# Kernel optimization log

Hardware: AMD Instinct MI355X
Metric: run time of the kernel (lower is better)

## Reference

```python
"""Hybrid diffusion / flow-matching backbone: DEPTH layers of a parallel-head-group trunk.

Each layer has two sub-layers, both with sandwich RMSNorm and adaLN modulation:
  1. token mixing: ONE combined input projection whose columns are split into
     (a) a grouped-query attention head group (per-head RMS-normalised q/k, 2-D axial
         rotary over the latent grid, bidirectional, swept in 128-query blocks) and
     (b) an FNet Fourier head group (real part of the 2-D DFT over (positions,
         group channels) per channel group, then a per-group linear map);
     each group output is RMS-normalised, the groups are concatenated, and ONE
     output projection maps back to D_MODEL.
  2. channel mixing: gated MLP with a centred width-3 depthwise convolution over
     positions on the gate branch before GELU (ConvGLU / MixFFN style).
Context tokens form an un-noised prefix that runs through the SAME weights,
modulated by c_ctx instead of c; they read only context tokens, latent tokens
read all context tokens plus all latent tokens.

Inputs:  x (BATCH, SEQ, D_MODEL), c (BATCH, D_MODEL), ctx (BATCH, CTX_LEN, D_MODEL),
         c_ctx (D_MODEL,), plus per-layer stacked weights (leading axis DEPTH).
Output:  latent stream (BATCH, SEQ, D_MODEL).
"""
import jax, jax.numpy as jnp
from jax import lax

D_MODEL = 2048
BATCH = 8
SEQ = 2048
DEPTH = 2

GRID_W = 64
CTX_LEN = 256
MIX_WIDTH = D_MODEL
ATTN_WIDTH = MIX_WIDTH // 2
FOURIER_WIDTH = MIX_WIDTH - ATTN_WIDTH
HEAD_DIM = 128
N_Q_HEADS = ATTN_WIDTH // HEAD_DIM
N_KV_HEADS = max(1, N_Q_HEADS // 4)
Q_PER_KV = N_Q_HEADS // N_KV_HEADS
FOURIER_GROUP = 128
N_FOURIER_GROUPS = FOURIER_WIDTH // FOURIER_GROUP
FFN_DIM = ((8 * D_MODEL // 3 + 255) // 256) * 256
ROPE_THETA = 10000.0
Q_BLOCK = 128
EPS = 1e-6
N_MOD = 6
Q_END = N_Q_HEADS * HEAD_DIM
K_END = Q_END + N_KV_HEADS * HEAD_DIM
V_END = K_END + N_KV_HEADS * HEAD_DIM
IN_WIDTH = V_END + FOURIER_WIDTH


def rms_norm(x, g):
    xf = x.astype(jnp.float32)
    y = xf * lax.rsqrt(jnp.mean(xf * xf, axis=-1, keepdims=True) + EPS)
    return (y * g.astype(jnp.float32)).astype(x.dtype)


def modulate(x, g_pre, shift, scale):
    return rms_norm(x, g_pre) * (1 + scale) + shift


def rope_tables(n):
    """2-D axial rotary angles: first 32 pairs encode row, last 32 pairs encode column."""
    rows = n // GRID_W
    row = jnp.repeat(jnp.arange(rows), GRID_W).astype(jnp.float32)
    col = jnp.tile(jnp.arange(GRID_W), rows).astype(jnp.float32)
    n_pairs_axis = HEAD_DIM // 4
    freqs = ROPE_THETA ** (-jnp.arange(n_pairs_axis, dtype=jnp.float32) / n_pairs_axis)
    ang = jnp.concatenate([row[:, None] * freqs, col[:, None] * freqs], axis=-1)
    return jnp.cos(ang), jnp.sin(ang)


def apply_rope(x, cos, sin):
    """x: (B, N, ..., HEAD_DIM); adjacent channel pairs are rotated."""
    n = x.shape[1]
    bshape = (1, n) + (1,) * (x.ndim - 3) + (HEAD_DIM // 2,)
    c, s = cos.reshape(bshape), sin.reshape(bshape)
    xf = x.astype(jnp.float32).reshape(x.shape[:-1] + (HEAD_DIM // 2, 2))
    e, o = xf[..., 0], xf[..., 1]
    out = jnp.stack([e * c - o * s, e * s + o * c], axis=-1)
    return out.reshape(x.shape).astype(x.dtype)


def attend(q, k, v):
    """q: (B, Tq, KVH, G, hd); k, v: (B, Tk, KVH, hd) -> (B, Tq, KVH, G, hd)."""
    s = jnp.einsum('bqkgd,bskd->bkgqs', q, k).astype(jnp.float32) * (HEAD_DIM ** -0.5)
    p = jax.nn.softmax(s, axis=-1).astype(v.dtype)
    return jnp.einsum('bkgqs,bskd->bqkgd', p, v)


def latent_attention(q, k_lat, v_lat, k_ctx, v_ctx):
    """Latent queries attend in one softmax to all latent keys plus all context keys."""
    b, n = q.shape[:2]
    k_all = jnp.concatenate([k_lat, k_ctx], axis=1)
    v_all = jnp.concatenate([v_lat, v_ctx], axis=1)
    nb = n // Q_BLOCK
    qb = jnp.moveaxis(q.reshape((b, nb, Q_BLOCK) + q.shape[2:]), 1, 0)
    out = lax.map(lambda blk: attend(blk, k_all, v_all), qb)
    return jnp.moveaxis(out, 0, 1).reshape(b, n, ATTN_WIDTH)


def split_proj(p):
    b, t = p.shape[:2]
    q = p[..., :Q_END].reshape(b, t, N_KV_HEADS, Q_PER_KV, HEAD_DIM)
    k = p[..., Q_END:K_END].reshape(b, t, N_KV_HEADS, HEAD_DIM)
    v = p[..., K_END:V_END].reshape(b, t, N_KV_HEADS, HEAD_DIM)
    f = p[..., V_END:]
    return q, k, v, f


def fourier_mix(u, w_four):
    """u: (B, T, FOURIER_WIDTH). Real part of the 2-D DFT over (positions, group channels)."""
    b, t = u.shape[:2]
    g = u.reshape(b, t, N_FOURIER_GROUPS, FOURIER_GROUP).astype(jnp.float32)
    f = jnp.fft.fft2(g, axes=(1, 3), norm='ortho').real.astype(u.dtype)
    return jnp.einsum('btgc,gcd->btgd', f, w_four).reshape(b, t, FOURIER_WIDTH)


def merge_groups(attn_out, four_out, g_attn, g_four, w_out):
    y = jnp.concatenate([rms_norm(attn_out, g_attn), rms_norm(four_out, g_four)], axis=-1)
    return y @ w_out


def dwconv3(u, w, b):
    """Centred width-3 depthwise convolution over positions with zero padding."""
    up = jnp.pad(u, ((0, 0), (1, 1), (0, 0)))
    return up[:, :-2] * w[0] + up[:, 1:-1] * w[1] + up[:, 2:] * w[2] + b


def conv_glu(h, w_up, conv_w, conv_b, w_down):
    u = h @ w_up
    gate, val = u[..., :FFN_DIM], u[..., FFN_DIM:]
    return (jax.nn.gelu(dwconv3(gate, conv_w, conv_b)) * val) @ w_down


def setup_inputs(seed: int = 0) -> dict:
    key = jax.random.key(seed)
    ks = jax.random.split(key, 21)
    f32 = jnp.float32

    def nrm(k, shape, s):
        return s * jax.random.normal(k, shape, f32)

    def gain(k, shape):
        return 1.0 + 0.1 * jax.random.normal(k, shape, f32)

    return {
        "x": nrm(ks[0], (BATCH, SEQ, D_MODEL), 1.0),
        "c": nrm(ks[1], (BATCH, D_MODEL), 1.0),
        "ctx": nrm(ks[2], (BATCH, CTX_LEN, D_MODEL), 1.0),
        "c_ctx": nrm(ks[3], (D_MODEL,), 1.0),
        "w_mod": nrm(ks[4], (DEPTH, D_MODEL, N_MOD * D_MODEL), 0.5 * D_MODEL ** -0.5),
        "b_mod": nrm(ks[5], (DEPTH, N_MOD * D_MODEL), 0.02),
        "g_pre_mix": gain(ks[6], (DEPTH, D_MODEL)),
        "g_post_mix": gain(ks[7], (DEPTH, D_MODEL)),
        "g_pre_ffn": gain(ks[8], (DEPTH, D_MODEL)),
        "g_post_ffn": gain(ks[9], (DEPTH, D_MODEL)),
        "w_in": nrm(ks[10], (DEPTH, D_MODEL, IN_WIDTH), D_MODEL ** -0.5),
        "q_norm": gain(ks[11], (DEPTH, HEAD_DIM)),
        "k_norm": gain(ks[12], (DEPTH, HEAD_DIM)),
        "w_four": nrm(ks[13], (DEPTH, N_FOURIER_GROUPS, FOURIER_GROUP, FOURIER_GROUP), FOURIER_GROUP ** -0.5),
        "g_attn_out": gain(ks[14], (DEPTH, ATTN_WIDTH)),
        "g_four_out": gain(ks[15], (DEPTH, FOURIER_WIDTH)),
        "w_out": nrm(ks[16], (DEPTH, MIX_WIDTH, D_MODEL), MIX_WIDTH ** -0.5),
        "w_up": nrm(ks[17], (DEPTH, D_MODEL, 2 * FFN_DIM), D_MODEL ** -0.5),
        "conv_w": nrm(ks[18], (DEPTH, 3, FFN_DIM), 3 ** -0.5),
        "conv_b": nrm(ks[19], (DEPTH, FFN_DIM), 0.02),
        "w_down": nrm(ks[20], (DEPTH, FFN_DIM, D_MODEL), FFN_DIM ** -0.5),
    }


def reference(x, c, ctx, c_ctx, w_mod, b_mod, g_pre_mix, g_post_mix, g_pre_ffn, g_post_ffn,
              w_in, q_norm, k_norm, w_four, g_attn_out, g_four_out, w_out,
              w_up, conv_w, conv_b, w_down):
    b, n, d = x.shape
    ROWS = n // GRID_W
    cos, sin = rope_tables(ROWS * GRID_W)
    xc = ctx
    silu_c = jax.nn.silu(c)
    silu_cc = jax.nn.silu(c_ctx)

    for i in range(DEPTH):
        last = i == DEPTH - 1
        mod_l = (silu_c @ w_mod[i] + b_mod[i]).reshape(b, N_MOD, 1, d)
        mod_c = (silu_cc @ w_mod[i] + b_mod[i]).reshape(N_MOD, d)

        h_l = modulate(x, g_pre_mix[i], mod_l[:, 0], mod_l[:, 1])
        h_c = modulate(xc, g_pre_mix[i], mod_c[0], mod_c[1])

        q_l, k_l, v_l, f_l = split_proj(h_l @ w_in[i])
        q_l = apply_rope(rms_norm(q_l, q_norm[i]), cos, sin)
        k_l = apply_rope(rms_norm(k_l, k_norm[i]), cos, sin)

        if last:
            p_kv = h_c @ w_in[i][:, Q_END:V_END]
            k_c = rms_norm(p_kv[..., :K_END - Q_END].reshape(b, -1, N_KV_HEADS, HEAD_DIM), k_norm[i])
            v_c = p_kv[..., K_END - Q_END:].reshape(b, -1, N_KV_HEADS, HEAD_DIM)
        else:
            q_c, k_c, v_c, f_c = split_proj(h_c @ w_in[i])
            q_c = rms_norm(q_c, q_norm[i])
            k_c = rms_norm(k_c, k_norm[i])

        attn_l = latent_attention(q_l, k_l, v_l, k_c, v_c)
        four_l = fourier_mix(f_l, w_four[i])
        mix_l = merge_groups(attn_l, four_l, g_attn_out[i], g_four_out[i], w_out[i])
        x_new = x + mod_l[:, 2] * rms_norm(mix_l, g_post_mix[i])

        if not last:
            attn_c = attend(q_c, k_c, v_c).reshape(b, -1, ATTN_WIDTH)
            four_c = fourier_mix(f_c, w_four[i])
            mix_c = merge_groups(attn_c, four_c, g_attn_out[i], g_four_out[i], w_out[i])
            xc = xc + mod_c[2] * rms_norm(mix_c, g_post_mix[i])
        x = x_new

        h_l = modulate(x, g_pre_ffn[i], mod_l[:, 3], mod_l[:, 4])
        y_l = conv_glu(h_l, w_up[i], conv_w[i], conv_b[i], w_down[i])
        x = x + mod_l[:, 5] * rms_norm(y_l, g_post_ffn[i])
        if not last:
            h_c = modulate(xc, g_pre_ffn[i], mod_c[3], mod_c[4])
            y_c = conv_glu(h_c, w_up[i], conv_w[i], conv_b[i], w_down[i])
            xc = xc + mod_c[5] * rms_norm(y_c, g_post_ffn[i])

    return x
```

## Files before the change

kernel.hip:

```cpp
#include <hip/hip_runtime.h>
#include <hip/hip_bf16.h>
#include <hip/hip_cooperative_groups.h>
#include <cstdio>
#include <cstdint>
namespace cg = cooperative_groups;

constexpr int DM = 2048, NB = 8, SEQ = 2048, CTXL = 256, DEPTH = 2;
constexpr int ML = NB * SEQ, MC = NB * CTXL, MT = ML + MC;
constexpr int INW = 2560, QKVW = 1536, FFN = 5632, UPW = 2 * FFN, NMODC = 6 * DM;
constexpr int SKV = SEQ + CTXL;
constexpr float EPS = 1e-6f;
constexpr int NTHREADS = 512, NWAVES = 8;

#define LAS __attribute__((address_space(3)))
typedef unsigned short bf16_t;
typedef short bf16x8 __attribute__((ext_vector_type(8)));
typedef float f32x4 __attribute__((ext_vector_type(4)));
typedef float f32x2 __attribute__((ext_vector_type(2)));
typedef unsigned u32x4 __attribute__((ext_vector_type(4)));
typedef unsigned u32x2 __attribute__((ext_vector_type(2)));
using f32x16 = __attribute__((ext_vector_type(16))) float;
using s16x4 = __attribute__((ext_vector_type(4))) short;

constexpr size_t MiB = 1u << 20;
constexpr size_t WS_MOD = 1 * MiB;
constexpr size_t WS_MODP = 2 * MiB;
constexpr size_t WS_CWS = 16 * MiB;
constexpr size_t WS_D256 = 17 * MiB;
constexpr size_t WS_D2048 = 18 * MiB;
constexpr size_t WS_WIN = 34 * MiB;
constexpr size_t WS_WOUT = 54 * MiB;
constexpr size_t WS_WUP = 70 * MiB;
constexpr size_t WS_WDN = 158 * MiB;
constexpr size_t WS_XC = 202 * MiB;
constexpr size_t WS_H = 218 * MiB;
constexpr size_t WS_MIX = 290 * MiB;
constexpr size_t WS_R1 = 362 * MiB;
constexpr size_t WS_P = WS_R1;
constexpr size_t WS_QN = WS_R1 + 90 * MiB;
constexpr size_t WS_KALL = WS_R1 + 126 * MiB;
constexpr size_t WS_VALL = WS_R1 + 135 * MiB;
constexpr size_t WS_YTL = WS_R1 + 144 * MiB;
constexpr size_t WS_YTC = WS_R1 + 208 * MiB;
constexpr size_t WS_ATTO = WS_R1 + 216 * MiB;
constexpr size_t WS_FOURO = WS_R1 + 252 * MiB;
constexpr size_t WS_ZP = WS_R1 + 200 * MiB;
constexpr size_t WS_GV = WS_R1 + 207 * MiB;
constexpr size_t WS_VV = WS_R1 + 214 * MiB;
constexpr size_t WS_NYQ = 1 * MiB + 960 * 1024;
constexpr size_t WS_YPART = WS_R1 + 288 * MiB;
constexpr size_t WS_XS = WS_R1 + 320 * MiB;
constexpr size_t WS_END = WS_R1 + 396 * MiB;
constexpr int CWL_OFF = 131072 + 1024;
constexpr int QKP_OFF = CWL_OFF + 4096;
constexpr int LDS_BYTES = 131072 + 1024 + 4096 + 8192;

struct Params { const float* in[21]; float* out; unsigned char* ws; };
typedef const __attribute__((address_space(4))) Params* KP;

__device__ __forceinline__ unsigned cvt_pk_bf16(float lo, float hi) { unsigned r; asm volatile("v_cvt_pk_bf16_f32 %0, %1, %2" : "=v"(r) : "v"(lo), "v"(hi)); return r; }
__device__ __forceinline__ float bf_lo(unsigned w) { return __uint_as_float(w << 16); }
__device__ __forceinline__ float bf_hi(unsigned w) { return __uint_as_float(w & 0xffff0000u); }
__device__ __forceinline__ float wave_sum(float v) {
#pragma unroll
    for (int o = 1; o < 64; o <<= 1) v += __shfl_xor(v, o);
    return v;
}
__device__ __forceinline__ float gelu_tanh(float z) {
    const float t = z * (0.044715f * z * z + 1.f);
    const float e = __builtin_amdgcn_exp2f(t * (-2.f * 0.7978845608028654f * 1.4426950408889634f));
    return z * __builtin_amdgcn_rcpf(1.f + e);
}

namespace pg8 {
constexpr int BM = 256, BK = 64, HALF = 128, HTB = HALF * BK * 2, STAGE_BYTES = 8 * HTB, NXCD = 8, WGM = 8;
__device__ __forceinline__ int lds_byte(int r, int c) { const int st = (r >> 4) * 2 + (c >> 5), rr = r & 15, cc = c & 31, ob = rr * 64 + cc * 2; return st * 1024 + (ob ^ (((ob >> 9) & 1) << 5)); }
__device__ __forceinline__ void stage_rc(int b, int& R, int& C) { const int st = b / 1024, sb = b % 1024, swz = sb ^ (((sb >> 9) & 1) << 5); R = (st >> 1) * 16 + swz / 64; C = (st & 1) * 32 + (swz % 64) / 2; }
__device__ __forceinline__ int perm32(int rho) { const int n = rho >> 4, i = rho & 15; return 8 * (i >> 2) + 4 * n + (i & 3); }

struct Unit { int pm, pn, ks; };
struct Job {
    const bf16_t* A; const bf16_t* B; bf16_t* O;
    int lda, ldb, ldc, K, nM, nN;
    int ksplit; long ostride_ks;
    int amod, bdiv; long astride, bstride_m, bstride_n;
    int mode; float scale; bf16_t* O2;
    const float* cw; const float* cb; float* zp; float* gv; float* vv;
    bf16_t* qn; bf16_t* kall; bf16_t* vall;
    __device__ __forceinline__ const char* aptr(const Unit& u) const { return (const char*)(A + (size_t)(u.pm % amod) * astride + (size_t)u.ks * K); }
    __device__ __forceinline__ const char* bptr(const Unit& u) const { return (const char*)(B + (size_t)(u.pm / bdiv) * bstride_m + (size_t)u.pn * bstride_n + (size_t)u.ks * K); }
};
struct StaticOrder {
    int nM, nN, nwg, G, c;
    __device__ void init(int nM_, int nN_, int G_, int c_) { nM = nM_; nN = nN_; nwg = nM * nN; G = G_; c = c_; }
    __device__ bool next(int i, Unit& u) const {
        const long L = (long)i * G + c; if (L >= nwg) return false;
        int wgid = (int)L; { const int q = nwg / NXCD, r = nwg % NXCD, xcd = wgid % NXCD, off = wgid / NXCD; wgid = (xcd < r ? xcd * (q + 1) : r * (q + 1) + (xcd - r) * q) + off; }
        const int nig = WGM * nN, gid = wgid / nig, fm = gid * WGM, gsz = (nM - fm) < WGM ? (nM - fm) : WGM;
        u.pm = fm + ((wgid % nig) % gsz); u.pn = (wgid % nig) / gsz; u.ks = 0; return true;
    }
};

__device__ __forceinline__ void epilogue(const Job& J, const f32x4 (&acc)[2][2][4][2], const Unit& u, int wr, int wc, int fr, int fq, LAS unsigned char* lds, int upar) {
    asm volatile("" : "+v"(fr), "+v"(fq));
    const float sc = J.scale;
    if (J.mode == 0 || (J.mode == 3 && u.pn >= 6)) {
        const int row0 = u.pm * BM + wr * 64 + fr, col0 = u.pn * BM + wc * 32 + 8 * fq;
#pragma unroll
        for (int ai = 0; ai < 2; ++ai)
#pragma unroll
            for (int m = 0; m < 4; ++m) { bf16_t* rowp = J.O + (size_t)u.ks * J.ostride_ks + (size_t)(row0 + ai * HALF + m * 16) * J.ldc + col0;
#pragma unroll
                for (int bj = 0; bj < 2; ++bj) { const f32x4 v0 = acc[ai][bj][m][0] * sc, v1 = acc[ai][bj][m][1] * sc;
                    u32x4 w; w.x = cvt_pk_bf16(v0[0], v0[1]); w.y = cvt_pk_bf16(v0[2], v0[3]); w.z = cvt_pk_bf16(v1[0], v1[1]); w.w = cvt_pk_bf16(v1[2], v1[3]);
                    *(u32x4*)(rowp + bj * HALF) = w; } }
    } else if (J.mode == 3) {
        const bool lat = u.pm < 64, nrm = u.pn < 5;
        const int rl0 = wr * 64 + fr, cl = wc * 32 + 8 * fq;
        if (nrm) {
            LAS float* part = (LAS float*)(lds + QKP_OFF);
#pragma unroll
            for (int ai = 0; ai < 2; ++ai)
#pragma unroll
                for (int m = 0; m < 4; ++m)
#pragma unroll
                    for (int bj = 0; bj < 2; ++bj) { const f32x4 a = acc[ai][bj][m][0], b = acc[ai][bj][m][1];
                        float sq = (a[0] * a[0] + a[1] * a[1]) + (a[2] * a[2] + a[3] * a[3]) + (b[0] * b[0] + b[1] * b[1]) + (b[2] * b[2] + b[3] * b[3]);
                        sq += __shfl_xor(sq, 16); sq += __shfl_xor(sq, 32);
                        if (fq == 0) part[(rl0 + 128 * ai + 16 * m) * 8 + bj * 4 + wc] = sq; }
            asm volatile("s_waitcnt lgkmcnt(0)" ::: "memory"); __builtin_amdgcn_s_barrier(); asm volatile("" ::: "memory");
        }
        const LAS float* nw = (const LAS float*)(lds + CWL_OFF) + (u.pn == 4 ? 128 : 0) + cl;
        float gw[8];
        { const f32x4 a = *(const LAS f32x4*)nw, b = *(const LAS f32x4*)(nw + 4); gw[0] = a[0]; gw[1] = a[1]; gw[2] = a[2]; gw[3] = a[3]; gw[4] = b[0]; gw[5] = b[1]; gw[6] = b[2]; gw[7] = b[3]; }
        float frq[4];
#pragma unroll
        for (int i = 0; i < 4; ++i) frq[i] = __builtin_amdgcn_exp2f(-(float)((16 * wc + 4 * fq + i) & 31) * (13.287712379549449f / 32.f));
#pragma unroll
        for (int ai = 0; ai < 2; ++ai)
#pragma unroll
            for (int m = 0; m < 4; ++m) {
                const int rl = rl0 + 128 * ai + 16 * m, t = ((u.pm & 7) << 8) + rl;
                float cs[4], sn[4];
#pragma unroll
                for (int i = 0; i < 4; ++i) { cs[i] = 1.f; sn[i] = 0.f; }
                if (lat && nrm) { const float pos = (float)(wc < 2 ? (t >> 6) : (t & 63));
#pragma unroll
                    for (int i = 0; i < 4; ++i) { float rev = pos * frq[i] * 0.15915494309189535f; rev -= floorf(rev); cs[i] = __builtin_amdgcn_cosf(rev); sn[i] = __builtin_amdgcn_sinf(rev); } }
                const size_t row = (size_t)u.pm * BM + rl;
                const size_t kvrow = lat ? (size_t)(u.pm >> 3) * SKV + t : (size_t)(u.pm - 64) * SKV + SEQ + rl;
#pragma unroll
                for (int bj = 0; bj < 2; ++bj) {
                    float v[8];
#pragma unroll
                    for (int e = 0; e < 8; ++e) v[e] = acc[ai][bj][m][e >> 2][e & 3];
                    if (nrm) { const f32x4 p4 = *(const LAS f32x4*)((const LAS float*)(lds + QKP_OFF) + rl * 8 + bj * 4);
                        const float rs = __builtin_amdgcn_rsqf(((p4[0] + p4[1]) + (p4[2] + p4[3])) * (1.f / 128.f) + EPS);
#pragma unroll
                        for (int i = 0; i < 4; ++i) { const float e0 = v[2 * i] * rs * gw[2 * i], o0 = v[2 * i + 1] * rs * gw[2 * i + 1];
                            v[2 * i] = e0 * cs[i] - o0 * sn[i]; v[2 * i + 1] = e0 * sn[i] + o0 * cs[i]; } }
                    u32x4 w; w.x = cvt_pk_bf16(v[0], v[1]); w.y = cvt_pk_bf16(v[2], v[3]); w.z = cvt_pk_bf16(v[4], v[5]); w.w = cvt_pk_bf16(v[6], v[7]);
                    bf16_t* dst = u.pn < 4 ? J.qn + row * 1024 + (2 * u.pn + bj) * 128 + cl : (u.pn == 4 ? J.kall : J.vall) + kvrow * 256 + bj * 128 + cl;
                    *(u32x4*)dst = w;
                }
                __builtin_amdgcn_sched_barrier(0);
            }
    } else if (J.mode == 2) {
        const int colg = u.pn * 128 + wc * 32 + 8 * fq, rowb = u.pm * BM + wr * 128 + fr * 8;
        const LAS float* cwl = (const LAS float*)(lds + CWL_OFF + upar * 2048) + wc * 32 + 8 * fq;
        f32x2 w0[4], w1[4], w2[4], bb[4];
#pragma unroll
        for (int h = 0; h < 2; ++h) { const f32x4 a = *(const LAS f32x4*)(cwl + 4 * h), b = *(const LAS f32x4*)(cwl + 128 + 4 * h), c = *(const LAS f32x4*)(cwl + 256 + 4 * h), d = *(const LAS f32x4*)(cwl + 384 + 4 * h);
            w0[2 * h] = (f32x2){a[0], a[1]}; w0[2 * h + 1] = (f32x2){a[2], a[3]}; w1[2 * h] = (f32x2){b[0], b[1]}; w1[2 * h + 1] = (f32x2){b[2], b[3]};
            w2[2 * h] = (f32x2){c[0], c[1]}; w2[2 * h + 1] = (f32x2){c[2], c[3]}; bb[2 * h] = (f32x2){d[0], d[1]}; bb[2 * h + 1] = (f32x2){d[2], d[3]}; }
#define GP2(j, q) ((f32x2){acc[(j) >> 2][0][(j) & 3][(q) >> 1][((q) & 1) * 2], acc[(j) >> 2][0][(j) & 3][(q) >> 1][((q) & 1) * 2 + 1]})
#define VP2(j, q) ((f32x2){acc[(j) >> 2][1][(j) & 3][(q) >> 1][((q) & 1) * 2], acc[(j) >> 2][1][(j) & 3][(q) >> 1][((q) & 1) * 2 + 1]})
        f32x2 gprev[4], gnext[4];
#pragma unroll
        for (int q = 0; q < 4; ++q) {
            const f32x2 last = GP2(7, q), first = GP2(0, q);
            gprev[q].x = __uint_as_float((unsigned)__builtin_amdgcn_update_dpp(0, (int)__float_as_uint(last.x), 0x111, 0xf, 0xf, false));
            gprev[q].y = __uint_as_float((unsigned)__builtin_amdgcn_update_dpp(0, (int)__float_as_uint(last.y), 0x111, 0xf, 0xf, false));
            gnext[q].x = __uint_as_float((unsigned)__builtin_amdgcn_update_dpp(0, (int)__float_as_uint(first.x), 0x101, 0xf, 0xf, false));
            gnext[q].y = __uint_as_float((unsigned)__builtin_amdgcn_update_dpp(0, (int)__float_as_uint(first.y), 0x101, 0xf, 0xf, false));
        }
        bf16_t* orow = J.O + (size_t)rowb * FFN + colg;
#pragma unroll
        for (int j = 0; j < 8; ++j) {
            f32x2 z[4]; unsigned ow[4];
#pragma unroll
            for (int q = 0; q < 4; ++q) {
                const f32x2 gp = j == 0 ? gprev[q] : GP2(j == 0 ? 0 : j - 1, q);
                const f32x2 gn = j == 7 ? gnext[q] : GP2(j == 7 ? 7 : j + 1, q);
                z[q] = gp * w0[q] + (GP2(j, q) * w1[q] + (gn * w2[q] + bb[q]));
                const f32x2 zz = z[q], t = zz * (zz * zz * 0.044715f + 1.0f), ex = t * (-2.302208198f);
                f32x2 d; d.x = __builtin_amdgcn_exp2f(ex.x); d.y = __builtin_amdgcn_exp2f(ex.y); d = d + 1.0f;
                f32x2 r; r.x = __builtin_amdgcn_rcpf(d.x); r.y = __builtin_amdgcn_rcpf(d.y);
                const f32x2 a = zz * r * VP2(j, q);
                ow[q] = cvt_pk_bf16(a.x, a.y);
            }
            u32x4 w; w.x = ow[0]; w.y = ow[1]; w.z = ow[2]; w.w = ow[3];
            *(u32x4*)(orow + (size_t)j * FFN) = w;
            if ((j == 0 && fr == 0) || (j == 7 && fr == 15)) {
                const size_t sb = (size_t)(u.pm * 4 + wr * 2 + (j == 7 ? 1 : 0)) * FFN + colg;
                *(f32x4*)(J.zp + sb) = (f32x4){z[0].x, z[0].y, z[1].x, z[1].y}; *(f32x4*)(J.zp + sb + 4) = (f32x4){z[2].x, z[2].y, z[3].x, z[3].y};
                *(f32x4*)(J.gv + sb) = acc[j >> 2][0][j & 3][0]; *(f32x4*)(J.gv + sb + 4) = acc[j >> 2][0][j & 3][1];
                *(f32x4*)(J.vv + sb) = acc[j >> 2][1][j & 3][0]; *(f32x4*)(J.vv + sb + 4) = acc[j >> 2][1][j & 3][1];
            }
        }
#undef GP2
#undef VP2
    } else {
        const bool lat = u.pn < 64;
        const int b = lat ? (u.pn >> 3) : (u.pn - 64), tbase = lat ? (u.pn & 7) * 256 : 0;
        const int ldy = lat ? SEQ : 2 * CTXL; const size_t halfoff = lat ? (size_t)1024 * SEQ : (size_t)CTXL;
        bf16_t* base = (lat ? J.O + (size_t)(b * 2048 + u.pm * 128) * ldy : J.O2 + (size_t)(b * 1024 + u.pm * 128) * ldy) + tbase + wc * 32 + 8 * fq;
#pragma unroll
        for (int ai = 0; ai < 2; ++ai)
#pragma unroll
            for (int m = 0; m < 4; ++m) { bf16_t* rowp = base + (size_t)(wr * 64 + m * 16 + fr) * ldy + ai * halfoff;
#pragma unroll
                for (int bj = 0; bj < 2; ++bj) { const f32x4 v0 = acc[ai][bj][m][0] * sc, v1 = acc[ai][bj][m][1] * sc;
                    u32x4 w; w.x = cvt_pk_bf16(v0[0], v0[1]); w.y = cvt_pk_bf16(v0[2], v0[3]); w.z = cvt_pk_bf16(v1[0], v1[1]); w.w = cvt_pk_bf16(v1[2], v1[3]);
                    *(u32x4*)(rowp + bj * HALF) = w; } }
    }
}

__device__ __forceinline__ void gemm_phase(LAS unsigned char* lds, const Job& g, const StaticOrder& S, const int tid) {
    const int wid = __builtin_amdgcn_readfirstlane(tid >> 6), lane = tid & 63, wr = wid >> 2, wc = wid & 3, fr = lane & 15, fq = lane >> 4;
    const int K = g.K, nt = K / BK;
    unsigned voffA[2], voffB[2];
#pragma unroll
    for (int i = 0; i < 2; ++i) { int R, C; stage_rc(tid * 16 + i * 8192, R, C); const int Rb = (R & ~31) + perm32(R & 31);
        const int Ra = g.mode == 2 ? ((R >> 6) * 128 + (R & 15) * 8 + ((R >> 4) & 3)) : R;
        voffA[i] = (unsigned)(Ra * g.lda + C) * 2u; voffB[i] = (unsigned)(Rb * g.ldb + C) * 2u; }
    const size_t kstep = (size_t)(BK * 2);
    const size_t hstepA = (size_t)(g.mode == 2 ? 4 : HALF) * g.lda * 2, hstepB = (size_t)HALF * g.ldb * 2;
    const unsigned ldsw = (unsigned)wid * 1024u;
    const int aoff = lds_byte(wr * 64 + fr, fq * 8), boff = lds_byte(wc * 32 + fr, fq * 8);
#define PG8_SA(b, h) (((b) * 2 + (h)) * HTB)
#define PG8_SB(b, h) ((4 + (b) * 2 + (h)) * HTB)
#define PG8_STAGE(bufoff, gbase, voff) do { _Pragma("unroll") for (int _i = 0; _i < 2; ++_i) \
        __builtin_amdgcn_global_load_lds((const unsigned*)((const char*)(gbase) + (voff)[_i]), (LAS unsigned*)(lds + (bufoff) + ldsw + _i * 8192), 16, 0, 0); } while (0)
#define PG8_LDA(dst, b, h) do { _Pragma("unroll") for (int m = 0; m < 4; ++m) _Pragma("unroll") for (int k = 0; k < 2; ++k) dst[m][k] = *(const LAS bf16x8*)(lds + PG8_SA(b, h) + aoff + m * 2048 + k * 1024); } while (0)
#define PG8_LDB(dst, b, h) do { _Pragma("unroll") for (int n = 0; n < 2; ++n) _Pragma("unroll") for (int k = 0; k < 2; ++k) dst[n][k] = *(const LAS bf16x8*)(lds + PG8_SB(b, h) + boff + n * 2048 + k * 1024); } while (0)
#define PG8_MMA(ai, bj, At, Bt) do { __builtin_amdgcn_s_setprio(1); _Pragma("unroll") for (int m = 0; m < 4; ++m) _Pragma("unroll") for (int n = 0; n < 2; ++n) _Pragma("unroll") for (int k = 0; k < 2; ++k) \
        acc[ai][bj][m][n] = __builtin_amdgcn_mfma_f32_16x16x32_bf16(Bt[n][k], At[m][k], acc[ai][bj][m][n], 0, 0, 0); __builtin_amdgcn_s_setprio(0); } while (0)
#define PG8_WAIT_V(n) asm volatile("s_waitcnt vmcnt(" #n ")" ::: "memory")
#define PG8_WAIT_L(n) asm volatile("s_waitcnt lgkmcnt(" #n ")" ::: "memory")
#define PG8_BAR __builtin_amdgcn_s_barrier()
#define PG8_SCHED __builtin_amdgcn_sched_barrier(0)
    Unit cur, nxt; int ui = 0;
#define PG8_FIXKS(u) do { if (g.ksplit > 1) { (u).ks = (u).pn / g.nN; (u).pn -= (u).ks * g.nN; } } while (0)
    if (!S.next(0, cur)) return;
    PG8_FIXKS(cur);
    f32x4 acc[2][2][4][2];
#pragma unroll
    for (int a = 0; a < 2; ++a)
#pragma unroll
        for (int b = 0; b < 2; ++b)
#pragma unroll
            for (int m = 0; m < 4; ++m)
#pragma unroll
                for (int n = 0; n < 2; ++n) acc[a][b][m][n] = (f32x4){0.f, 0.f, 0.f, 0.f};
    bf16x8 At[4][2], B0[2][2], B1[2][2];
    const char* cA = g.aptr(cur); const char* cB = g.bptr(cur);
    PG8_STAGE(PG8_SB(0, 0), cB, voffB); PG8_STAGE(PG8_SB(0, 1), cB + hstepB, voffB); PG8_STAGE(PG8_SA(0, 0), cA, voffA); PG8_STAGE(PG8_SA(0, 1), cA + hstepA, voffA);
    if (wr == 1) PG8_BAR;
// ... 385 lines not shown
#pragma unroll
        for (int j = 0; j < 4; ++j) { const u32x2 w = *(const u32x2*)(attO + (size_t)row * 1024 + j * 256 + lane * 4); a[j] = (f32x4){bf_lo(w.x), bf_hi(w.x), bf_lo(w.y), bf_hi(w.y)}; }
        if (row < ML) {
            const int b = row >> 11, k = row & 2047, kk = k <= 1024 ? k : 2048 - k; const float sg = k <= 1024 ? -1.f : 1.f;
            const bool hasS = (kk != 0 && kk != 1024);
            const bf16_t* crow = fourO + ((size_t)b * 2048 + (kk < 1024 ? kk : 0)) * 1024; const bf16_t* srow = fourO + ((size_t)b * 2048 + 1024 + (hasS ? kk : 0)) * 1024;
            u32x2 wc[4], wsn[4];
#pragma unroll
            for (int j = 0; j < 4; ++j) { wc[j] = *(const u32x2*)(crow + j * 256 + lane * 4); wsn[j] = *(const u32x2*)(srow + j * 256 + lane * 4); }
#pragma unroll
            for (int j = 0; j < 4; ++j) { f32x4 c = (f32x4){bf_lo(wc[j].x), bf_hi(wc[j].x), bf_lo(wc[j].y), bf_hi(wc[j].y)};
                if (kk == 1024) c = *(const f32x4*)(nyq + b * 1024 + j * 256 + lane * 4);
                const f32x4 sv = (f32x4){bf_lo(wsn[j].x), bf_hi(wsn[j].x), bf_lo(wsn[j].y), bf_hi(wsn[j].y)};
                f[j] = hasS ? c + sv * sg : c; }
        } else {
#pragma unroll
            for (int j = 0; j < 4; ++j) { const u32x2 w = *(const u32x2*)(fourO + (size_t)row * 1024 + j * 256 + lane * 4); f[j] = (f32x4){bf_lo(w.x), bf_hi(w.x), bf_lo(w.y), bf_hi(w.y)}; }
        }
#pragma unroll
        for (int j = 0; j < 4; ++j) {
            sa += (a[j].x * a[j].x + a[j].y * a[j].y) + (a[j].z * a[j].z + a[j].w * a[j].w);
            sf += (f[j].x * f[j].x + f[j].y * f[j].y) + (f[j].z * f[j].z + f[j].w * f[j].w); }
        const float ra = __builtin_amdgcn_rsqf(wave_sum(sa) * (1.f / 1024.f) + EPS), rf = __builtin_amdgcn_rsqf(wave_sum(sf) * (1.f / 1024.f) + EPS);
        bf16_t* yr = Y + (size_t)row * DM;
#pragma unroll
        for (int j = 0; j < 4; ++j) { const int e = j * 256 + lane * 4; const f32x4 ga = *(const f32x4*)(gattn + e), gf = *(const f32x4*)(gfour + e);
            const f32x4 va = a[j] * ra * ga, vf = f[j] * rf * gf; u32x2 w; w.x = cvt_pk_bf16(va.x, va.y); w.y = cvt_pk_bf16(va.z, va.w); *(u32x2*)(yr + e) = w;
            w.x = cvt_pk_bf16(vf.x, vf.y); w.y = cvt_pk_bf16(vf.z, vf.w); *(u32x2*)(yr + 1024 + e) = w; }
    }
}

__device__ __forceinline__ void nyq_phase(const bf16_t* YTL, float* nyq, int G, const int tid, const int bid) {
    const int lane = tid & 63, gw = bid * NWAVES + (tid >> 6), NGW = G * NWAVES;
    for (int idx = gw; idx < NB * 1024; idx += NGW) {
        const int b = idx >> 10, ch = idx & 1023;
        const bf16_t* r = YTL + ((size_t)(b * 2) * 1024 + ch) * SEQ + lane * 8;
        float s = 0.f;
#pragma unroll
        for (int i = 0; i < 4; ++i) { const u32x4 w = *(const u32x4*)(r + i * 512);
            s += (bf_lo(w.x) - bf_hi(w.x)) + (bf_lo(w.y) - bf_hi(w.y)) + (bf_lo(w.z) - bf_hi(w.z)) + (bf_lo(w.w) - bf_hi(w.w)); }
        s = wave_sum(s);
        if (lane == 0) nyq[idx] = s * (1.f / 512.f);
    }
}

__device__ __forceinline__ void glufix_phase(bf16_t* Aact, const float* zp, const float* gv, const float* vv, const float* cw, int nrows, int G, const int tid, const int bid) {
    const int gt = bid * NTHREADS + tid, NGT = G * NTHREADS;
    constexpr int NC4 = FFN / 4;
    const int nitems = (nrows / 256) * 4 * NC4;
    for (int it = gt; it < nitems; it += NGT) {
        const int brow = it / NC4, col = (it % NC4) * 4, k = brow & 3, pm = brow >> 2;
        const int r = pm * 256 + (k == 0 ? 0 : k == 1 ? 127 : k == 2 ? 128 : 255);
        const int slen = r < ML ? SEQ : CTXL;
        f32x4 miss = (f32x4){0.f, 0.f, 0.f, 0.f}; const float* wsel = cw + ((k & 1) ? 2 * FFN : 0) + col;
        if (k == 0) { if ((r % slen) != 0) miss = *(const f32x4*)(gv + (size_t)(brow - 1) * FFN + col); }
        else if (k == 3) { if (((r + 1) % slen) != 0) miss = *(const f32x4*)(gv + (size_t)(brow + 1) * FFN + col); }
        else miss = *(const f32x4*)(gv + (size_t)(k == 1 ? brow + 1 : brow - 1) * FFN + col);
        const f32x4 z = *(const f32x4*)(zp + (size_t)brow * FFN + col) + miss * *(const f32x4*)wsel, v = *(const f32x4*)(vv + (size_t)brow * FFN + col);
        u32x2 w; w.x = cvt_pk_bf16(gelu_tanh(z.x) * v.x, gelu_tanh(z.y) * v.y); w.y = cvt_pk_bf16(gelu_tanh(z.z) * v.z, gelu_tanh(z.w) * v.w);
        *(u32x2*)(Aact + (size_t)r * FFN + col) = w;
    }
}

#define XB_TMO      128
#define XB_XCNT(j)  (256  + 64 * (j))
#define XB_XSUB(j)  (1280 + 64 * (j))
#define XB_XGEN(j)  (2304 + 64 * (j))
#define XB_TOP      3328
#define XB_TOPGEN   3392
#define XCD_BAR_WORDS 3456
#define XB_SPIN_CAP (1u << 18)
__device__ __forceinline__ unsigned xb_ld(unsigned* p)              { return __hip_atomic_load(p, __ATOMIC_RELAXED, __HIP_MEMORY_SCOPE_AGENT); }
__device__ __forceinline__ unsigned xb_add(unsigned* p, unsigned v) { return __hip_atomic_fetch_add(p, v, __ATOMIC_RELAXED, __HIP_MEMORY_SCOPE_AGENT); }
__device__ __forceinline__ unsigned xb_xcc_id() { return (unsigned)__builtin_amdgcn_s_getreg((3 << 11) | 20) & 0xFu; }
#define XB_SPIN(cond, bar) do { unsigned _sp = 0; while (cond) { __builtin_amdgcn_s_sleep(1); \
    if ((++_sp & 255u) == 0u) { if (xb_ld(&(bar)[XB_TMO])) break; if (_sp > XB_SPIN_CAP) { atomicAdd(&(bar)[XB_TMO], 1u); break; } } } } while (0)
struct XcdBarrier { unsigned* bar; unsigned x; volatile LAS unsigned* st; };
__device__ __forceinline__ void xcd_barrier_complete(unsigned* bar, unsigned x, unsigned& nloc, unsigned& nx) {
    const unsigned G = gridDim.x * gridDim.y * gridDim.z;
    unsigned sum, cnt, mine, sp = 0u;
    for (;;) {
        sum = 0u; cnt = 0u; mine = 0u;
#pragma unroll
        for (unsigned j = 0; j < 16; ++j) { const unsigned c = xb_ld(&bar[XB_XCNT(j)]); sum += c; cnt += (c > 0u) ? 1u : 0u; mine = (j == x) ? c : mine; }
        if (sum == G) break;
        __builtin_amdgcn_s_sleep(1);
        if ((++sp & 255u) == 0u) { if (xb_ld(&bar[XB_TMO])) break; if (sp > XB_SPIN_CAP) { atomicAdd(&bar[XB_TMO], 1u); break; } }
    }
    nloc = mine > 0u ? mine : 1u; nx = cnt > 0u ? cnt : 1u;
}
__device__ __forceinline__ void xcd_barrier(const XcdBarrier& b, const int tid) {
    asm volatile("s_waitcnt vmcnt(0)" ::: "memory");
    __syncthreads();
    if (tid == 0) {
        unsigned* bar = b.bar;
        __builtin_amdgcn_s_waitcnt(0);
        unsigned nloc = b.st[0], nx = b.st[1];
        if (nloc == 0u) { xcd_barrier_complete(bar, b.x, nloc, nx); b.st[0] = nloc; b.st[1] = nx; }
        const unsigned old = xb_add(&bar[XB_XSUB(b.x)], 1u);
        const unsigned gen = old / nloc;
        if (old + 1u == (gen + 1u) * nloc) {
            __builtin_amdgcn_fence(__ATOMIC_RELEASE, "agent");
            asm volatile("s_waitcnt vmcnt(0)" ::: "memory");
            const unsigned og = xb_add(&bar[XB_TOP], 1u);
            const unsigned tg = og / nx;
            if (og + 1u == (tg + 1u) * nx) xb_add(&bar[XB_TOPGEN], 1u);
            else XB_SPIN(xb_ld(&bar[XB_TOPGEN]) == tg, bar);
            __builtin_amdgcn_fence(__ATOMIC_ACQUIRE, "agent");
            xb_add(&bar[XB_XGEN(b.x)], 1u);
            asm volatile("s_waitcnt vmcnt(0)" ::: "memory");
        } else {
            XB_SPIN(xb_ld(&bar[XB_XGEN(b.x)]) == gen, bar);
            __builtin_amdgcn_fence(__ATOMIC_ACQUIRE, "agent");
            asm volatile("s_waitcnt vmcnt(0)" ::: "memory");
        }
    }
    __syncthreads();
}

enum { ST_P0 = 0, ST_P0B, ST_RM0, ST_G1, ST_QK, ST_ATT, ST_MRG, ST_G2, ST_RM1, ST_G3, ST_CGLU, ST_G4, ST_RM2 };

__global__ void __launch_bounds__(NTHREADS, 2) fwd_megakernel(Params p_arg) {
    (void)p_arg;
    extern __shared__ __attribute__((aligned(16))) unsigned char lds_raw[];
    cg::grid_group grid = cg::this_grid();
    const int G = gridDim.x;
    const int wv_u = __builtin_amdgcn_readfirstlane((int)(threadIdx.x >> 6));
    {
        volatile LAS unsigned* st0 = (volatile LAS unsigned*)((LAS unsigned char*)lds_raw + 131072);
        if (threadIdx.x < 2) st0[threadIdx.x] = 0u;
        __syncthreads();
        if (threadIdx.x == 0) { KP pp0 = (KP)__builtin_amdgcn_kernarg_segment_ptr(); (void)xb_add((unsigned*)pp0->ws + XB_XCNT(xb_xcc_id()), 1u); }
    }

    constexpr int NSTEPS = 3 + 10 * DEPTH;
#pragma unroll 1
    for (int step = 0; step < NSTEPS; ++step) {
        unsigned zv; asm volatile("v_mov_b32 %0, 0" : "=v"(zv));
        const int tid = wv_u * 64 + (int)__builtin_amdgcn_mbcnt_hi(~0u, __builtin_amdgcn_mbcnt_lo(~0u, zv));
        int bid = blockIdx.x; asm volatile("" : "+s"(bid));
        KP pp = (KP)__builtin_amdgcn_kernarg_segment_ptr(); asm volatile("" : "+s"(pp));
        unsigned char* ws = pp->ws;
        LAS unsigned char* lds = (LAS unsigned char*)lds_raw;
        float* mod = (float*)(ws + WS_MOD);
        bf16_t* Hb = (bf16_t*)(ws + WS_H); bf16_t* MIX = (bf16_t*)(ws + WS_MIX); bf16_t* U = (bf16_t*)(ws + WS_R1);
        bf16_t* Pb = (bf16_t*)(ws + WS_P); bf16_t* Qn = (bf16_t*)(ws + WS_QN); bf16_t* Kall = (bf16_t*)(ws + WS_KALL); bf16_t* Vall = (bf16_t*)(ws + WS_VALL);
        bf16_t* YTL = (bf16_t*)(ws + WS_YTL); bf16_t* YTC = (bf16_t*)(ws + WS_YTC); bf16_t* attO = (bf16_t*)(ws + WS_ATTO); bf16_t* fourO = (bf16_t*)(ws + WS_FOURO);
        bf16_t* XS = (bf16_t*)(ws + WS_XS); bf16_t* YPART = (bf16_t*)(ws + WS_YPART);
        const int kind = step < 3 ? step : 3 + (step - 3) % 10;
        const int L = step < 3 ? 0 : (step - 3) / 10;
        const bool lastL = (L == DEPTH - 1);
        const int mrows = lastL ? ML : MT;
        const float* modL = mod + (size_t)L * 9 * NMODC;
        int njobs = 0;
        if (kind == ST_P0) phase0(pp, lds, G, tid, bid);
        else if (kind == ST_P0B) phase0b(pp, G, tid, bid);
        else if (kind == ST_RM0 || kind == ST_RM1 || kind == ST_RM2) {
            RM a;
            a.srcL = pp->in[0]; a.srcC = pp->in[2]; a.srcB = nullptr; a.dstF = nullptr; a.dstB = nullptr; a.y = nullptr; a.ysplit = nullptr; a.gate = nullptr; a.gpost = nullptr;
            if (kind == ST_RM0) { a.nrows = MT; a.H = Hb; a.gpre = pp->in[6]; a.shift = mod; a.scale = mod + DM; }
            else if (kind == ST_RM1) { a.nrows = mrows; a.srcB = L == 0 ? nullptr : XS; a.dstB = XS; a.y = MIX; a.ysplit = lastL ? nullptr : YPART; a.gate = modL + 2 * DM; a.gpost = pp->in[7] + L * DM;
                a.H = Hb; a.gpre = pp->in[8] + L * DM; a.shift = modL + 3 * DM; a.scale = modL + 4 * DM; }
            else { a.nrows = mrows; a.srcB = XS; a.dstB = lastL ? nullptr : XS; a.dstF = pp->out; a.y = MIX; a.ysplit = lastL ? nullptr : YPART; a.gate = modL + 5 * DM; a.gpost = pp->in[9] + L * DM;
                a.H = lastL ? nullptr : Hb; a.gpre = pp->in[6] + (L + 1) * DM; a.shift = modL + 9 * NMODC; a.scale = modL + 9 * NMODC + DM; }
            resid_mod(a, G, tid, bid);
        }
        else if (kind == ST_QK) { njobs = 1; }
        else if (kind == ST_MRG) merge_phase(attO, fourO, (const float*)(ws + WS_NYQ), pp->in[14] + L * 1024, pp->in[15] + L * 1024, Hb, mrows, G, tid, bid);
        else if (kind == ST_CGLU) glufix_phase(U, (const float*)(ws + WS_ZP), (const float*)(ws + WS_GV), (const float*)(ws + WS_VV), pp->in[18] + (size_t)L * 3 * FFN, mrows, G, tid, bid);
        else if (kind == ST_ATT) {
            const int nunits = lastL ? 512 : 576;
            for (int u = bid; u < nunits; u += G) {
                const att::bf16 *Qb, *Kh, *Vh; bf16_t* Ob; int seq;
                if (u < 512) {
                    int pair, j;
                    if (G == 256) { const int i = u >> 8, cc = u & 255; pair = i * 8 + (cc & 7); j = cc >> 3; } else { pair = u >> 5; j = u & 31; }
                    const int b = pair >> 1, kvh = pair & 1, gq = j >> 3, qb = j & 7, h = kvh * 4 + gq;
                    const size_t qrow = (size_t)b * SEQ + qb * 256;
                    Qb = (const att::bf16*)(Qn + qrow * 1024 + h * 128); Ob = attO + qrow * 1024 + h * 128;
                    Kh = (const att::bf16*)(Kall + (size_t)b * SKV * 256 + kvh * 128); Vh = (const att::bf16*)(Vall + (size_t)b * SKV * 256 + kvh * 128); seq = SKV;
                } else {
                    const int v = u - 512, b = v >> 3, h = v & 7;
                    const size_t qrow = (size_t)ML + b * CTXL;
                    Qb = (const att::bf16*)(Qn + qrow * 1024 + h * 128); Ob = attO + qrow * 1024 + h * 128;
                    Kh = (const att::bf16*)(Kall + ((size_t)b * SKV + SEQ) * 256 + (h >> 2) * 128); Vh = (const att::bf16*)(Vall + ((size_t)b * SKV + SEQ) * 256 + (h >> 2) * 128); seq = CTXL;
                }
                att::attn_dense_body(Qb, Kh, Vh, Ob, seq, (char*)lds_raw, tid);
                __syncthreads();
            }
            nyq_phase(YTL, (float*)(ws + WS_NYQ), G, tid, bid);
            njobs = lastL ? 1 : 2;
        }
        else njobs = ((kind == ST_G2 || kind == ST_G4) && !lastL) ? 2 : 1;

        for (int j = 0; j < njobs; ++j) {
            pg8::Job J; J.ksplit = 1; J.ostride_ks = 0; J.amod = 1 << 30; J.bdiv = 1 << 30; J.bstride_m = 0; J.mode = 0; J.scale = 1.f; J.O2 = nullptr; J.cw = nullptr; J.cb = nullptr; J.zp = nullptr; J.gv = nullptr; J.vv = nullptr; J.qn = nullptr; J.kall = nullptr; J.vall = nullptr;
            if (kind == ST_G1) { J.A = Hb; J.lda = DM; J.B = (const bf16_t*)(ws + WS_WIN) + (size_t)L * INW * DM; J.ldb = DM; J.K = DM; J.nM = MT / 256; J.nN = INW / 256; J.O = Pb; J.ldc = INW; J.mode = 3; J.qn = Qn; J.kall = Kall; J.vall = Vall; }
            else if (kind == ST_QK) { J.A = (const bf16_t*)(ws + WS_CWS) + (size_t)L * 8 * 256 * 128; J.lda = 128; J.B = Pb + QKVW; J.ldb = INW; J.K = 128; J.nM = 8; J.nN = mrows / 256;
                J.bdiv = 1; J.bstride_m = 128; J.O = YTL; J.O2 = YTC; J.ldc = 0; J.mode = 1; }
            else if (kind == ST_ATT) {
                if (j == 0) { J.A = (const bf16_t*)(ws + WS_D2048); J.lda = 2048; J.amod = 8; J.B = YTL; J.ldb = 2048; J.bdiv = 4; J.bstride_m = (long)1024 * 2048; J.K = 2048; J.nM = 64; J.nN = 4;
                    J.O = fourO; J.ldc = 1024; J.scale = 1.f / 512.f; }
                else { J.A = (const bf16_t*)(ws + WS_D256); J.lda = 512; J.amod = 1; J.B = YTC; J.ldb = 512; J.bdiv = 1; J.bstride_m = (long)1024 * 512; J.K = 512; J.nM = 8; J.nN = 4;
                    J.O = fourO + (size_t)ML * 1024; J.ldc = 1024; J.scale = 0.005524271728019903f; }
            }
            else if (kind == ST_G2) { J.A = Hb; J.lda = DM; J.B = (const bf16_t*)(ws + WS_WOUT) + (size_t)L * DM * DM; J.ldb = DM; J.K = DM; J.nM = ML / 256; J.nN = DM / 256; J.O = MIX; J.ldc = DM;
                if (j == 1) { J.A = Hb + (size_t)ML * DM; J.nM = MC / 256; J.ksplit = 4; J.K = DM / 4; J.O = YPART; J.ostride_ks = (long)MC * DM; } }
            else if (kind == ST_G3) { J.A = Hb; J.lda = DM; J.B = (const bf16_t*)(ws + WS_WUP) + (size_t)L * UPW * DM; J.ldb = DM; J.K = DM; J.nM = mrows / 256; J.nN = UPW / 256; J.O = U; J.ldc = FFN; J.mode = 2;
                J.cw = pp->in[18] + (size_t)L * 3 * FFN; J.cb = pp->in[19] + (size_t)L * FFN; J.zp = (float*)(ws + WS_ZP); J.gv = (float*)(ws + WS_GV); J.vv = (float*)(ws + WS_VV); }
            else { J.A = U; J.lda = FFN; J.B = (const bf16_t*)(ws + WS_WDN) + (size_t)L * DM * FFN; J.ldb = FFN; J.K = FFN; J.nM = ML / 256; J.nN = DM / 256; J.O = MIX; J.ldc = DM;
                if (j == 1) { J.A = U + (size_t)ML * FFN; J.nM = MC / 256; J.ksplit = 4; J.K = FFN / 4; J.O = YPART; J.ostride_ks = (long)MC * DM; } }
            J.astride = (long)256 * J.lda; J.bstride_n = (long)256 * J.ldb;
            pg8::StaticOrder S; S.init(J.nM, J.nN * J.ksplit, G, bid);
            if (kind == ST_G1 && tid < 256) ((LAS float*)(lds + CWL_OFF))[tid] = tid < 128 ? pp->in[11][L * 128 + tid] : pp->in[12][L * 128 + tid - 128];
            __syncthreads();
            pg8::gemm_phase(lds, J, S, tid);
        }
        if (gridDim.y == 0x7fff) grid.sync();
        { XcdBarrier xb; xb.bar = (unsigned*)ws; xb.x = xb_xcc_id(); xb.st = (volatile LAS unsigned*)(lds + 131072); xcd_barrier(xb, tid); }
    }
}

extern "C" void kernel_launch(void* const* d_in, const int* in_sizes, int n_in, void* d_out, int out_size, void* d_ws, size_t ws_size, hipStream_t stream) {
    static int grid = 0;
    if (grid == 0) {
        if (n_in != 21 || out_size != ML * DM || ws_size < WS_END) { fprintf(stderr, "kernel_launch: unexpected shapes: n_in %d out %d ws %zu (need %zu)\n", n_in, out_size, ws_size, (size_t)WS_END); grid = -1; return; }
        int dev = 0, cus = 0, per_cu = 0;
        (void)hipGetDevice(&dev); (void)hipDeviceGetAttribute(&cus, hipDeviceAttributeMultiprocessorCount, dev);
        if (hipFuncSetAttribute((const void*)fwd_megakernel, hipFuncAttributeMaxDynamicSharedMemorySize, LDS_BYTES) != hipSuccess) { fprintf(stderr, "kernel_launch: hipFuncSetAttribute failed\n"); grid = -1; return; }
        if (hipOccupancyMaxActiveBlocksPerMultiprocessor(&per_cu, (const void*)fwd_megakernel, NTHREADS, LDS_BYTES) != hipSuccess || per_cu < 1) { fprintf(stderr, "kernel_launch: occupancy query gave %d\n", per_cu); (void)hipGetLastError(); per_cu = 1; }
        grid = cus;
        if (grid > cus * per_cu) grid = cus * per_cu;
    }
    if (grid < 0) return;
    if (hipMemsetAsync(d_ws, 0, 65536, stream) != hipSuccess) { fprintf(stderr, "kernel_launch: hipMemsetAsync failed\n"); return; }
    Params p{};
    for (int i = 0; i < 21; ++i) p.in[i] = (const float*)d_in[i];
    p.out = (float*)d_out; p.ws = (unsigned char*)d_ws;
    void* args[] = {&p};
    hipError_t e = hipLaunchCooperativeKernel((const void*)fwd_megakernel, dim3(grid), dim3(NTHREADS), args, LDS_BYTES, stream);
    if (e != hipSuccess) fprintf(stderr, "cooperative launch failed: %s (grid %d)\n", hipGetErrorString(e), grid);
}
```

Baseline: 3.885 ms.

## Fuse final-layer FFN residual RMSNorm into down-projection GEMM epilogue

For the last layer, the down-projection GEMM gains a new epilogue mode that computes per-row sum-of-squares partials, exchanges them across the 8 column tiles of each row panel through a global buffer and counter spin-wait, then applies the RMSNorm, gate and residual add and writes fp32 output directly. The separate final RMS/residual step is skipped. Tile scheduling switches to a panel-ordered mapping so all column tiles of a row panel run concurrently. This removes one full pass over the activation tensor and a grid barrier, but adds intra-GEMM cross-workgroup spinning, which relies on co-residency and risks stalls.

```diff
diff --git a/kernel.hip b/kernel.hip
--- a/kernel.hip
+++ b/kernel.hip
@@ -86,14 +86,16 @@
     int amod, bdiv; long astride, bstride_m, bstride_n;
     int mode; float scale; bf16_t* O2;
     const float* cw; const float* cb; float* zp; float* gv; float* vv;
+    const bf16_t* xs; float* outf; const float* gate; const float* gpost; float* xbuf; unsigned* pcnt;
     bf16_t* qn; bf16_t* kall; bf16_t* vall;
     __device__ __forceinline__ const char* aptr(const Unit& u) const { return (const char*)(A + (size_t)(u.pm % amod) * astride + (size_t)u.ks * K); }
     __device__ __forceinline__ const char* bptr(const Unit& u) const { return (const char*)(B + (size_t)(u.pm / bdiv) * bstride_m + (size_t)u.pn * bstride_n + (size_t)u.ks * K); }
 };
 struct StaticOrder {
-    int nM, nN, nwg, G, c;
-    __device__ void init(int nM_, int nN_, int G_, int c_) { nM = nM_; nN = nN_; nwg = nM * nN; G = G_; c = c_; }
+    int nM, nN, nwg, G, c, panel;
+    __device__ void init(int nM_, int nN_, int G_, int c_) { nM = nM_; nN = nN_; nwg = nM * nN; G = G_; c = c_; panel = 0; }
     __device__ bool next(int i, Unit& u) const {
+        if (panel) { const int cp = (G % 8 == 0) ? (c % 8) * (G / 8) + c / 8 : c; const long Lp = (long)i * G + cp; if (Lp >= nwg) return false; u.pm = (int)(Lp / nN); u.pn = (int)(Lp % nN); u.ks = 0; return true; }
         const long L = (long)i * G + c; if (L >= nwg) return false;
         int wgid = (int)L; { const int q = nwg / NXCD, r = nwg % NXCD, xcd = wgid % NXCD, off = wgid / NXCD; wgid = (xcd < r ? xcd * (q + 1) : r * (q + 1) + (xcd - r) * q) + off; }
         const int nig = WGM * nN, gid = wgid / nig, fm = gid * WGM, gsz = (nM - fm) < WGM ? (nM - fm) : WGM;
@@ -114,6 +116,56 @@
                 for (int bj = 0; bj < 2; ++bj) { const f32x4 v0 = acc[ai][bj][m][0] * sc, v1 = acc[ai][bj][m][1] * sc;
                     u32x4 w; w.x = cvt_pk_bf16(v0[0], v0[1]); w.y = cvt_pk_bf16(v0[2], v0[3]); w.z = cvt_pk_bf16(v1[0], v1[1]); w.w = cvt_pk_bf16(v1[2], v1[3]);
                     *(u32x4*)(rowp + bj * HALF) = w; } }
+    } else if (J.mode == 4) {
+        const int lane = fq * 16 + fr, wid = wr * 4 + wc, rl0 = wr * 64 + fr;
+        LAS float* part = (LAS float*)(lds + QKP_OFF);
+        LAS float* Srs = part + 1024;
+#pragma unroll
+        for (int ai = 0; ai < 2; ++ai)
+#pragma unroll
+            for (int m = 0; m < 4; ++m) { float sq = 0.f;
+#pragma unroll
+                for (int bj = 0; bj < 2; ++bj)
+#pragma unroll
+                    for (int n = 0; n < 2; ++n) { const f32x4 a = acc[ai][bj][m][n]; sq += (a[0] * a[0] + a[1] * a[1]) + (a[2] * a[2] + a[3] * a[3]); }
+                sq += __shfl_xor(sq, 16); sq += __shfl_xor(sq, 32);
+                if (fq == 0) part[(rl0 + 128 * ai + 16 * m) * 4 + wc] = sq; }
+        asm volatile("s_waitcnt lgkmcnt(0)" ::: "memory"); __builtin_amdgcn_s_barrier(); asm volatile("" ::: "memory");
+        const int prow = wid * 32 + (lane & 31);
+        if (lane < 32) { const f32x4 p4 = *(const LAS f32x4*)(part + prow * 4);
+            __hip_atomic_store(J.xbuf + ((size_t)u.pm * BM + prow) * 8 + u.pn, (p4[0] + p4[1]) + (p4[2] + p4[3]), __ATOMIC_RELAXED, __HIP_MEMORY_SCOPE_AGENT); }
+        asm volatile("s_waitcnt vmcnt(0)" ::: "memory");
+        if (lane == 0) __hip_atomic_fetch_add(J.pcnt + 64 * u.pm, 1u, __ATOMIC_RELAXED, __HIP_MEMORY_SCOPE_AGENT);
+        if (wid == 0) { unsigned sp = 0;
+            while ((unsigned)__builtin_amdgcn_readfirstlane((int)__hip_atomic_load(J.pcnt + 64 * u.pm, __ATOMIC_RELAXED, __HIP_MEMORY_SCOPE_AGENT)) < 64u) { __builtin_amdgcn_s_sleep(2); if (++sp > (1u << 16)) break; }
+            __builtin_amdgcn_fence(__ATOMIC_ACQUIRE, "agent"); }
+        asm volatile("s_waitcnt vmcnt(0) lgkmcnt(0)" ::: "memory"); __builtin_amdgcn_s_barrier(); asm volatile("" ::: "memory");
+        if (lane < 32) { const float* xb = J.xbuf + ((size_t)u.pm * BM + prow) * 8; float t = 0.f;
+#pragma unroll
+            for (int q = 0; q < 8; ++q) t += __hip_atomic_load(xb + q, __ATOMIC_RELAXED, __HIP_MEMORY_SCOPE_AGENT);
+            Srs[prow] = __builtin_amdgcn_rsqf(t * (1.f / DM) + EPS); }
+        asm volatile("s_waitcnt lgkmcnt(0)" ::: "memory"); __builtin_amdgcn_s_barrier(); asm volatile("" ::: "memory");
+        const int col0 = u.pn * BM + wc * 32 + 8 * fq;
+        const float* gt = J.gate + (size_t)(u.pm >> 3) * NMODC + col0; const float* gp = J.gpost + col0;
+        float gg[2][8];
+#pragma unroll
+        for (int bj = 0; bj < 2; ++bj)
+#pragma unroll
+            for (int h = 0; h < 2; ++h) { const f32x4 a = *(const f32x4*)(gt + bj * HALF + 4 * h), b = *(const f32x4*)(gp + bj * HALF + 4 * h);
+#pragma unroll
+                for (int i = 0; i < 4; ++i) gg[bj][4 * h + i] = a[i] * b[i]; }
+#pragma unroll
+        for (int ai = 0; ai < 2; ++ai)
+#pragma unroll
+            for (int m = 0; m < 4; ++m) { const int r = rl0 + 128 * ai + 16 * m; const float rs = Srs[r]; const size_t off = ((size_t)u.pm * BM + r) * DM + col0;
+#pragma unroll
+                for (int bj = 0; bj < 2; ++bj) { const u32x4 xw = *(const u32x4*)(J.xs + off + bj * HALF);
+                    const f32x4 a0 = acc[ai][bj][m][0], a1 = acc[ai][bj][m][1];
+                    f32x4 o0, o1;
+                    o0[0] = bf_lo(xw.x) + gg[bj][0] * rs * a0[0]; o0[1] = bf_hi(xw.x) + gg[bj][1] * rs * a0[1]; o0[2] = bf_lo(xw.y) + gg[bj][2] * rs * a0[2]; o0[3] = bf_hi(xw.y) + gg[bj][3] * rs * a0[3];
+                    o1[0] = bf_lo(xw.z) + gg[bj][4] * rs * a1[0]; o1[1] = bf_hi(xw.z) + gg[bj][5] * rs * a1[1]; o1[2] = bf_lo(xw.w) + gg[bj][6] * rs * a1[2]; o1[3] = bf_hi(xw.w) + gg[bj][7] * rs * a1[3];
+                    *(f32x4*)(J.outf + off + bj * HALF) = o0; *(f32x4*)(J.outf + off + bj * HALF + 4) = o1; }
+                __builtin_amdgcn_sched_barrier(0); }
     } else if (J.mode == 3) {
         const bool lat = u.pm < 64, nrm = u.pn < 5;
         const int rl0 = wr * 64 + fr, cl = wc * 32 + 8 * fq;
@@ -805,6 +857,7 @@
         const bool lastL = (L == DEPTH - 1);
         const int mrows = lastL ? ML : MT;
         const float* modL = mod + (size_t)L * 9 * NMODC;
+        if (kind == ST_RM2 && lastL) continue;
         int njobs = 0;
         if (kind == ST_P0) phase0(pp, lds, G, tid, bid);
         else if (kind == ST_P0B) phase0b(pp, G, tid, bid);
@@ -847,7 +900,7 @@
         else njobs = ((kind == ST_G2 || kind == ST_G4) && !lastL) ? 2 : 1;
 
         for (int j = 0; j < njobs; ++j) {
-            pg8::Job J; J.ksplit = 1; J.ostride_ks = 0; J.amod = 1 << 30; J.bdiv = 1 << 30; J.bstride_m = 0; J.mode = 0; J.scale = 1.f; J.O2 = nullptr; J.cw = nullptr; J.cb = nullptr; J.zp = nullptr; J.gv = nullptr; J.vv = nullptr; J.qn = nullptr; J.kall = nullptr; J.vall = nullptr;
+            pg8::Job J; J.ksplit = 1; J.ostride_ks = 0; J.amod = 1 << 30; J.bdiv = 1 << 30; J.bstride_m = 0; J.mode = 0; J.scale = 1.f; J.O2 = nullptr; J.cw = nullptr; J.cb = nullptr; J.zp = nullptr; J.gv = nullptr; J.vv = nullptr; J.qn = nullptr; J.kall = nullptr; J.vall = nullptr; J.xs = nullptr; J.outf = nullptr; J.gate = nullptr; J.gpost = nullptr; J.xbuf = nullptr; J.pcnt = nullptr;
             if (kind == ST_G1) { J.A = Hb; J.lda = DM; J.B = (const bf16_t*)(ws + WS_WIN) + (size_t)L * INW * DM; J.ldb = DM; J.K = DM; J.nM = MT / 256; J.nN = INW / 256; J.O = Pb; J.ldc = INW; J.mode = 3; J.qn = Qn; J.kall = Kall; J.vall = Vall; }
             else if (kind == ST_QK) { J.A = (const bf16_t*)(ws + WS_CWS) + (size_t)L * 8 * 256 * 128; J.lda = 128; J.B = Pb + QKVW; J.ldb = INW; J.K = 128; J.nM = 8; J.nN = mrows / 256;
                 J.bdiv = 1; J.bstride_m = 128; J.O = YTL; J.O2 = YTC; J.ldc = 0; J.mode = 1; }
@@ -862,9 +915,10 @@
             else if (kind == ST_G3) { J.A = Hb; J.lda = DM; J.B = (const bf16_t*)(ws + WS_WUP) + (size_t)L * UPW * DM; J.ldb = DM; J.K = DM; J.nM = mrows / 256; J.nN = UPW / 256; J.O = U; J.ldc = FFN; J.mode = 2;
                 J.cw = pp->in[18] + (size_t)L * 3 * FFN; J.cb = pp->in[19] + (size_t)L * FFN; J.zp = (float*)(ws + WS_ZP); J.gv = (float*)(ws + WS_GV); J.vv = (float*)(ws + WS_VV); }
             else { J.A = U; J.lda = FFN; J.B = (const bf16_t*)(ws + WS_WDN) + (size_t)L * DM * FFN; J.ldb = FFN; J.K = FFN; J.nM = ML / 256; J.nN = DM / 256; J.O = MIX; J.ldc = DM;
-                if (j == 1) { J.A = U + (size_t)ML * FFN; J.nM = MC / 256; J.ksplit = 4; J.K = FFN / 4; J.O = YPART; J.ostride_ks = (long)MC * DM; } }
+                if (j == 1) { J.A = U + (size_t)ML * FFN; J.nM = MC / 256; J.ksplit = 4; J.K = FFN / 4; J.O = YPART; J.ostride_ks = (long)MC * DM; }
+                if (lastL) { J.mode = 4; J.xs = XS; J.outf = pp->out; J.gate = modL + 5 * DM; J.gpost = pp->in[9] + L * DM; J.xbuf = (float*)(ws + WS_MODP); J.pcnt = (unsigned*)ws + 4096; } }
             J.astride = (long)256 * J.lda; J.bstride_n = (long)256 * J.ldb;
-            pg8::StaticOrder S; S.init(J.nM, J.nN * J.ksplit, G, bid);
+            pg8::StaticOrder S; S.init(J.nM, J.nN * J.ksplit, G, bid); S.panel = (J.mode == 4);
             if (kind == ST_G1 && tid < 256) ((LAS float*)(lds + CWL_OFF))[tid] = tid < 128 ? pp->in[11][L * 128 + tid] : pp->in[12][L * 128 + tid - 128];
             __syncthreads();
             pg8::gemm_phase(lds, J, S, tid);
```

After: 3.841 ms. No clear change (-1.1%).
